# Kernel tuning notes

Hardware: AMD Instinct MI355X
Metric: run time of the kernel (lower is better)

## Reference

```python
"""One inference step (prompt group + sample group) of a hybrid decoder layer stack.

Per layer (parallel branches, Griffin-style gated merge):
  u = RMSNorm(x)
  z = u @ w_in  -> columns split into [q (16x64) | k (4x64) | v (4x64) | conformer GLU input (2*1024) | branch gates (2*1024)]
  branch A (Conformer conv module): GLU -> causal depthwise conv (width 31) -> LayerNorm over channels -> swish -> pointwise proj to D_MODEL
  branch B (sliding-window GQA, window 128, learned per-head sinks, QK RMS-norm, rotary theta 1e4 on full head dim),
           computed in banded 128-query blocks, heads projected to D_MODEL
  mixed = sigmoid(g_attn) * B + sigmoid(g_conv) * A ; h = x + mixed @ w_out
  h = h + (relu(RMSNorm(h) @ w_ff1))^2 @ w_ff2                  (squared-ReLU MLP)
  x = h + sigmoid(RMSNorm(h) @ w_ple_gate) * (p[i] @ w_ple)     (per-layer input embedding)

Inputs:
  x_prompt (BATCH, SEQ, D_MODEL), positions 0..SEQ-1
  x_sample (DEC_BATCH, DEC_SEQ, D_MODEL), positions PAST_LEN..PAST_LEN+DEC_SEQ-1
  cache_k, cache_v (DEPTH, DEC_BATCH, min(WINDOW, PAST_LEN), N_KV_HEADS, HEAD_DIM): last window rows of
      normalised+rotated keys / values (positions PAST_LEN-WB..PAST_LEN-1)
  state_conv (DEPTH, DEC_BATCH, CONV_W-1, C_CONV): last 30 GLU-output rows feeding the depthwise conv
  p_prompt (DEPTH, BATCH, SEQ, D_PLE), p_sample (DEPTH, DEC_BATCH, DEC_SEQ, D_PLE)
  weights stacked with a leading DEPTH axis.
Output tuple:
  (y_prompt (BATCH, SEQ, D_MODEL), y_sample (DEC_BATCH, DEC_SEQ, D_MODEL),
   new_k_prompt, new_v_prompt (DEPTH, BATCH, WINDOW, N_KV_HEADS, HEAD_DIM),
   new_conv_prompt (DEPTH, BATCH, CONV_W-1, C_CONV),
   new_k_sample, new_v_sample (DEPTH, DEC_BATCH, WB, N_KV_HEADS, HEAD_DIM),
   new_conv_sample (DEPTH, DEC_BATCH, CONV_W-1, C_CONV))
"""
import jax, jax.numpy as jnp
from jax import lax

D_MODEL = 1024
BATCH = 4
SEQ = 8192
DEPTH = 1
DEC_BATCH = 128
DEC_SEQ = 1
PAST_LEN = 16384

N_HEADS = 16
N_KV_HEADS = 4
HEAD_DIM = 64
GROUP = N_HEADS // N_KV_HEADS
WINDOW = 128
BLOCK = WINDOW
ROPE_THETA = 10000.0
C_CONV = D_MODEL
CONV_W = 31
D_FF = 4 * D_MODEL
D_PLE = 256
EPS = 1e-6
NEG = -1e30
Q_W = N_HEADS * HEAD_DIM
KV_W = N_KV_HEADS * HEAD_DIM
D_IN = Q_W + 2 * KV_W + 2 * C_CONV + 2 * D_MODEL


def rmsnorm(x, g):
    xf = x.astype(jnp.float32)
    y = xf * lax.rsqrt(jnp.mean(xf * xf, axis=-1, keepdims=True) + EPS)
    return (y * g.astype(jnp.float32)).astype(x.dtype)


def layernorm(x, g, b):
    xf = x.astype(jnp.float32)
    mu = jnp.mean(xf, axis=-1, keepdims=True)
    var = jnp.mean(jnp.square(xf - mu), axis=-1, keepdims=True)
    y = (xf - mu) * lax.rsqrt(var + EPS) * g.astype(jnp.float32) + b.astype(jnp.float32)
    return y.astype(x.dtype)


def rope(x, pos):
    half = HEAD_DIM // 2
    inv = jnp.power(jnp.float32(ROPE_THETA), -jnp.arange(half, dtype=jnp.float32) / half)
    ang = pos.astype(jnp.float32)[:, None] * inv[None, :]
    cos = jnp.cos(ang)[None, :, None, :]
    sin = jnp.sin(ang)[None, :, None, :]
    xf = x.astype(jnp.float32)
    x1, x2 = xf[..., :half], xf[..., half:]
    return jnp.concatenate([x1 * cos - x2 * sin, x2 * cos + x1 * sin], axis=-1).astype(x.dtype)


def sink_attention(q, k, v, mask, sinks):
    s = jnp.einsum('bnqhgd,bnkhd->bnhgqk', q, k, preferred_element_type=jnp.float32) * (HEAD_DIM ** -0.5)
    s = jnp.where(mask[None, :, None, None], s, NEG)
    sk = sinks.astype(jnp.float32).reshape(N_KV_HEADS, GROUP)[None, None, :, :, None, None]
    m = jnp.maximum(jnp.max(s, axis=-1, keepdims=True), sk)
    e = jnp.exp(s - m)
    den = jnp.sum(e, axis=-1, keepdims=True) + jnp.exp(sk - m)
    pr = (e / den).astype(v.dtype)
    return jnp.einsum('bnhgqk,bnkhd->bnqhgd', pr, v)


def branch_inputs(x, pos, lp):
    B, T = x.shape[0], x.shape[1]
    u = rmsnorm(x, lp['ln1'])
    z = u @ lp['w_in']
    q, k, v, glu, gts = jnp.split(z, [Q_W, Q_W + KV_W, Q_W + 2 * KV_W, Q_W + 2 * KV_W + 2 * C_CONV], axis=-1)
    q = rope(rmsnorm(q.reshape(B, T, N_HEADS, HEAD_DIM), lp['q_norm']), pos)
    k = rope(rmsnorm(k.reshape(B, T, N_KV_HEADS, HEAD_DIM), lp['k_norm']), pos)
    v = v.reshape(B, T, N_KV_HEADS, HEAD_DIM)
    glu = glu + lp['b_glu']
    a = glu[..., :C_CONV] * jax.nn.sigmoid(glu[..., C_CONV:])
    return q, k, v, a, gts


def conv_branch(a_hist, lp):
    y = lax.conv_general_dilated(a_hist, lp['conv_dw'][:, None, :], (1,), 'VALID',
                                 dimension_numbers=('NWC', 'WIO', 'NWC'),
                                 feature_group_count=C_CONV) + lp['conv_dw_b']
    y = jax.nn.silu(layernorm(y, lp['conv_ln_g'], lp['conv_ln_b']))
    return y @ lp['w_conv_out'] + lp['b_conv_out']


def finish(x, attn_o, conv_o, gts, p, lp):
    g_attn, g_conv = jnp.split(gts, 2, axis=-1)
    mixed = jax.nn.sigmoid(g_attn) * (attn_o @ lp['w_o_attn']) + jax.nn.sigmoid(g_conv) * conv_o
    h = x + mixed @ lp['w_out']
    h = h + jnp.square(jax.nn.relu(rmsnorm(h, lp['ln2']) @ lp['w_ff1'])) @ lp['w_ff2']
    gate = jax.nn.sigmoid(rmsnorm(h, lp['ln_ple']) @ lp['w_ple_gate'])
    return h + gate * (p @ lp['w_ple'])


def prompt_layer(x, p, lp):
    B, S = x.shape[0], x.shape[1]
    pos = jnp.arange(S, dtype=jnp.int32)
    q, k, v, a, gts = branch_inputs(x, pos, lp)
    nb = S // BLOCK
    qb = q.reshape(B, nb, BLOCK, N_KV_HEADS, GROUP, HEAD_DIM)
    kb = k.reshape(B, nb, BLOCK, N_KV_HEADS, HEAD_DIM)
    vb = v.reshape(B, nb, BLOCK, N_KV_HEADS, HEAD_DIM)
    shift = ((0, 0), (1, 0), (0, 0), (0, 0), (0, 0))
    kc = jnp.concatenate([jnp.pad(kb[:, :-1], shift), kb], axis=2)
    vc = jnp.concatenate([jnp.pad(vb[:, :-1], shift), vb], axis=2)
    i = jnp.arange(BLOCK)[:, None]
    j = jnp.arange(2 * BLOCK)[None, :]
    rel = i - j + BLOCK
    band = (rel >= 0) & (rel < WINDOW)
    mask = band[None] & ((jnp.arange(nb)[:, None, None] > 0) | (j[None] >= BLOCK))
    attn_o = sink_attention(qb, kc, vc, mask, lp['sinks']).reshape(B, S, Q_W)
    a_hist = jnp.pad(a, ((0, 0), (CONV_W - 1, 0), (0, 0)))
    conv_o = conv_branch(a_hist, lp)
    y = finish(x, attn_o, conv_o, gts, p, lp)
    wb = min(WINDOW, S)
    return y, k[:, S - wb:], v[:, S - wb:], a[:, S - (CONV_W - 1):]


def sample_layer(x, p, ck, cv, cs, lp):
    Bd, T = x.shape[0], x.shape[1]
    wb = ck.shape[1]
    pos = PAST_LEN + jnp.arange(T, dtype=jnp.int32)
    q, k, v, a, gts = branch_inputs(x, pos, lp)
    kc = jnp.concatenate([ck.astype(k.dtype), k], axis=1)
    vc = jnp.concatenate([cv.astype(v.dtype), v], axis=1)
    kpos = PAST_LEN - wb + jnp.arange(wb + T, dtype=jnp.int32)
    rel = pos[:, None] - kpos[None, :]
    mask = ((rel >= 0) & (rel < WINDOW) & (kpos[None, :] >= 0))[None]
    qb = q.reshape(Bd, 1, T, N_KV_HEADS, GROUP, HEAD_DIM)
    attn_o = sink_attention(qb, kc[:, None], vc[:, None], mask, lp['sinks']).reshape(Bd, T, Q_W)
    a_hist = jnp.concatenate([cs.astype(a.dtype), a], axis=1)
    conv_o = conv_branch(a_hist, lp)
    y = finish(x, attn_o, conv_o, gts, p, lp)
    return y, kc[:, T:], vc[:, T:], a_hist[:, T:]


def setup_inputs(seed: int = 0) -> dict:
    key = jax.random.key(seed)
    ks = iter(jax.random.split(key, 40))
    f32 = jnp.float32

    def nrm(shape, scale):
        return jax.random.normal(next(ks), shape, f32) * scale

    L = DEPTH
    wb = min(WINDOW, PAST_LEN)
    return {
        "x_prompt": nrm((BATCH, SEQ, D_MODEL), 1.0),
        "x_sample": nrm((DEC_BATCH, DEC_SEQ, D_MODEL), 1.0),
        "cache_k": nrm((L, DEC_BATCH, wb, N_KV_HEADS, HEAD_DIM), 1.0),
        "cache_v": nrm((L, DEC_BATCH, wb, N_KV_HEADS, HEAD_DIM), 1.0),
        "state_conv": nrm((L, DEC_BATCH, CONV_W - 1, C_CONV), 0.5),
        "p_prompt": nrm((L, BATCH, SEQ, D_PLE), 1.0),
        "p_sample": nrm((L, DEC_BATCH, DEC_SEQ, D_PLE), 1.0),
        "ln1": 1.0 + nrm((L, D_MODEL), 0.02),
        "w_in": nrm((L, D_MODEL, D_IN), D_MODEL ** -0.5),
        "b_glu": nrm((L, 2 * C_CONV), 0.02),
        "q_norm": 1.0 + nrm((L, HEAD_DIM), 0.02),
        "k_norm": 1.0 + nrm((L, HEAD_DIM), 0.02),
        "sinks": nrm((L, N_HEADS), 0.5),
        "w_o_attn": nrm((L, Q_W, D_MODEL), Q_W ** -0.5),
        "conv_dw": nrm((L, CONV_W, C_CONV), CONV_W ** -0.5),
        "conv_dw_b": nrm((L, C_CONV), 0.02),
        "conv_ln_g": 1.0 + nrm((L, C_CONV), 0.02),
        "conv_ln_b": nrm((L, C_CONV), 0.02),
        "w_conv_out": nrm((L, C_CONV, D_MODEL), C_CONV ** -0.5),
        "b_conv_out": nrm((L, D_MODEL), 0.02),
        "w_out": nrm((L, D_MODEL, D_MODEL), D_MODEL ** -0.5),
        "ln2": 1.0 + nrm((L, D_MODEL), 0.02),
        "w_ff1": nrm((L, D_MODEL, D_FF), D_MODEL ** -0.5),
        "w_ff2": nrm((L, D_FF, D_MODEL), D_FF ** -0.5),
        "ln_ple": 1.0 + nrm((L, D_MODEL), 0.02),
        "w_ple_gate": nrm((L, D_MODEL, D_MODEL), D_MODEL ** -0.5),
        "w_ple": nrm((L, D_PLE, D_MODEL), D_PLE ** -0.5),
    }


def reference(x_prompt, x_sample, cache_k, cache_v, state_conv, p_prompt, p_sample,
              ln1, w_in, b_glu, q_norm, k_norm, sinks, w_o_attn, conv_dw, conv_dw_b,
              conv_ln_g, conv_ln_b, w_conv_out, b_conv_out, w_out, ln2, w_ff1, w_ff2,
              ln_ple, w_ple_gate, w_ple):
    xp, xs = x_prompt, x_sample
    kp_l, vp_l, cp_l, ks_l, vs_l, cs_l = [], [], [], [], [], []
    for i in range(DEPTH):
        lp = dict(ln1=ln1[i], w_in=w_in[i], b_glu=b_glu[i], q_norm=q_norm[i], k_norm=k_norm[i],
                  sinks=sinks[i], w_o_attn=w_o_attn[i], conv_dw=conv_dw[i], conv_dw_b=conv_dw_b[i],
                  conv_ln_g=conv_ln_g[i], conv_ln_b=conv_ln_b[i], w_conv_out=w_conv_out[i],
                  b_conv_out=b_conv_out[i], w_out=w_out[i], ln2=ln2[i], w_ff1=w_ff1[i],
                  w_ff2=w_ff2[i], ln_ple=ln_ple[i], w_ple_gate=w_ple_gate[i], w_ple=w_ple[i])
        xp, kp, vp, cp = prompt_layer(xp, p_prompt[i], lp)
        xs, ks_, vs_, cs_ = sample_layer(xs, p_sample[i], cache_k[i], cache_v[i], state_conv[i], lp)
        kp_l.append(kp); vp_l.append(vp); cp_l.append(cp)
        ks_l.append(ks_); vs_l.append(vs_); cs_l.append(cs_)
    new_k_prompt = jnp.stack(kp_l)
    new_v_prompt = jnp.stack(vp_l)
    new_conv_prompt = jnp.stack(cp_l)
    new_k_sample = jnp.stack(ks_l)
    new_v_sample = jnp.stack(vs_l)
    new_conv_sample = jnp.stack(cs_l)
    return (xp, xs, new_k_prompt, new_v_prompt, new_conv_prompt, new_k_sample, new_v_sample, new_conv_sample)
```

## Files before the change

kernel.hip:

```cpp
#include <hip/hip_runtime.h>
#include <hip/hip_cooperative_groups.h>
#include <cstdio>
#include <cstdint>
namespace cg = cooperative_groups;

#define LAS __attribute__((address_space(3)))
typedef unsigned short bf16_t;
typedef short bf16x8 __attribute__((ext_vector_type(8)));
typedef float f32x4 __attribute__((ext_vector_type(4)));
typedef float f32x2 __attribute__((ext_vector_type(2)));
typedef float f32x16 __attribute__((ext_vector_type(16)));
typedef unsigned u32x4 __attribute__((ext_vector_type(4)));
typedef unsigned u32x2 __attribute__((ext_vector_type(2)));

constexpr int SEQ = 8192, NBATCH = 4, MP = NBATCH * SEQ, NS = 128, MT = MP + NS, DM = 1024, DIN = 5632, DFF = 4096, DPLE = 256;
constexpr float EPS = 1e-6f, LOG2E = 1.4426950408889634f, QSCALE = 0.125f * 1.4426950408889634f, NEGBIG = -1e30f;

typedef __bf16 bf16x2_t __attribute__((ext_vector_type(2)));
__device__ __forceinline__ unsigned cvt_pk_bf16(float lo, float hi) { const f32x2 v = {lo, hi}; return __builtin_bit_cast(unsigned, __builtin_convertvector(v, bf16x2_t)); }
__device__ __forceinline__ float fsigmoid(float x) { return __builtin_amdgcn_rcpf(1.f + __builtin_amdgcn_exp2f(-LOG2E * x)); }
__device__ __forceinline__ float bf_lo(unsigned w) { return __uint_as_float(w << 16); }
__device__ __forceinline__ float bf_hi(unsigned w) { return __uint_as_float(w & 0xffff0000u); }
__device__ __forceinline__ float wave_sum(float v) {
#pragma unroll
// ... 17 lines not shown
    if (pn == 5) return 1280 + j;
    if (pn < 14) return 1536 + 1024 * bj + 128 * (pn - 6) + (j & 127);
    return 3584 + 1024 * bj + 128 * (pn - 14) + (j & 127);
}

namespace pg8 {
constexpr int BM = 256, BK = 64, HALF = 128, HTB = HALF * BK * 2, STAGE_BYTES = 8 * HTB, NXCD = 8, WGM = 4;
__host__ __device__ __forceinline__ int lds_byte(int r, int c) { const int st = (r >> 4) * 2 + (c >> 5), rr = r & 15, cc = c & 31, ob = rr * 64 + cc * 2; return st * 1024 + (ob ^ (((ob >> 9) & 1) << 5)); }
__host__ __device__ __forceinline__ void stage_rc(int b, int& R, int& C) { const int st = b / 1024, sb = b % 1024, swz = sb ^ (((sb >> 9) & 1) << 5); R = (st >> 1) * 16 + swz / 64; C = (st & 1) * 32 + (swz % 64) / 2; }
__host__ __device__ __forceinline__ int perm32(int rho) { const int n = rho >> 4, i = rho & 15; return 8 * (i >> 2) + 4 * n + (i & 3); }

struct Unit { int pm, pn; };
struct Gemm { const bf16_t* A; const bf16_t* Bt; int lda, ldb; int M, N, K; };

struct StaticOrder {
    int nM, nN, nwg, G, c;
    __host__ __device__ void init(int M, int N, int G_, int c_) { nM = M / BM; nN = N / BM; nwg = nM * nN; G = G_; c = c_; }
    __host__ __device__ bool next(int i, Unit& u) const {
        const long L = (long)i * G + c; if (L >= nwg) return false;
        int wgid = (int)L; { const int q = nwg / NXCD, r = nwg % NXCD, xcd = wgid % NXCD, off = wgid / NXCD; wgid = (xcd < r ? xcd * (q + 1) : r * (q + 1) + (xcd - r) * q) + off; }
        const int nig = WGM * nN, gid = wgid / nig, fm = gid * WGM, gsz = (nM - fm) < WGM ? (nM - fm) : WGM;
        u.pm = fm + ((wgid % nig) % gsz); u.pn = (wgid % nig) / gsz; return true;
    }
};

template <class Epi, bool DUAL = false>
__device__ __forceinline__ void gemm_phase(LAS unsigned char* lds, const Gemm g, const StaticOrder& S, const Epi& E, const Gemm g1 = Gemm{}) {
    int tid_ = threadIdx.x; asm volatile("" : "+v"(tid_));
    const int tid = tid_, wid = __builtin_amdgcn_readfirstlane(tid >> 6), lane = tid & 63, wr = wid >> 2, wc = wid & 3, fr = lane & 15, fq = lane >> 4;
    unsigned voffA[2], voffB[2];
#pragma unroll
    for (int i = 0; i < 2; ++i) { int R, C; stage_rc(tid * 16 + i * 8192, R, C); const int Rb = (R & ~31) + perm32(R & 31);
        voffA[i] = (unsigned)(R * g.lda + C) * 2u; voffB[i] = (unsigned)(Rb * g.ldb + C) * 2u; }
    const size_t kstep = (size_t)(BK * 2);
    const size_t hsA = (size_t)HALF * g.lda * 2, hsB = (size_t)HALF * g.ldb * 2;
    const size_t tsA = 2 * hsA, tsB = 2 * hsB;
    const unsigned ldsw = (unsigned)wid * 1024u;
// ... 194 lines not shown
                    *(u32x4*)(gates + (size_t)row * DM + c0) = w;
                }
        }
    }
};

struct EpiMix {
    static constexpr int HOOK_T = 16;
    const unsigned short* gates; const float* bco; bf16_t* mixed;
    __device__ __forceinline__ void mid(AccT& acc, const pg8::Unit& u, int wr, int wc, int fr, int fq) const {
        asm volatile("" : "+v"(fr), "+v"(fq));
        const int row0 = u.pm * 256 + wr * 64 + fr;
        f32x4 bb[2][2];
#pragma unroll
        for (int bj = 0; bj < 2; ++bj) { const int col = u.pn * 256 + 128 * bj + 32 * wc + 8 * fq; bb[bj][0] = *(const f32x4*)(bco + col); bb[bj][1] = *(const f32x4*)(bco + col + 4); }
#pragma unroll
        for (int ai = 0; ai < 2; ++ai) {
            u32x4 r[4][2];
#pragma unroll
            for (int m = 0; m < 4; ++m)
#pragma unroll
                for (int bj = 0; bj < 2; ++bj) r[m][bj] = *(const u32x4*)(gates + (size_t)(row0 + ai * 128 + m * 16) * DM + u.pn * 256 + 128 * bj + 32 * wc + 8 * fq);
            asm volatile("" ::: "memory");
#pragma unroll
            for (int m = 0; m < 4; ++m)
#pragma unroll
                for (int bj = 0; bj < 2; ++bj) { const u32x4 q = r[m][bj]; const unsigned w[4] = {q.x, q.y, q.z, q.w};
#pragma unroll
                    for (int e2 = 0; e2 < 4; ++e2) {
                        const float a0 = (float)(w[e2] & 0xffu), c0 = (float)((w[e2] >> 8) & 0xffu), a1 = (float)((w[e2] >> 16) & 0xffu), c1 = (float)(w[e2] >> 24);
                        ACC_E(acc, ai, bj, m, 2 * e2) = ACC_E(acc, ai, bj, m, 2 * e2) * (a0 * __builtin_amdgcn_rcpf(c0)) + bb[bj][(2 * e2) >> 2][(2 * e2) & 3];
                        ACC_E(acc, ai, bj, m, 2 * e2 + 1) = ACC_E(acc, ai, bj, m, 2 * e2 + 1) * (a1 * __builtin_amdgcn_rcpf(c1)) + bb[bj][(2 * e2 + 1) >> 2][(2 * e2 + 1) & 3]; } }
            asm volatile("" ::: "memory");
        }
    }
    __device__ __forceinline__ void operator()(const AccT& acc, const pg8::Unit& u, int wr, int wc, int fr, int fq, int which) const {
        asm volatile("" : "+v"(fr), "+v"(fq));
        const int row0 = u.pm * 256 + wr * 64 + fr;
        u32x4 s[4][2], pk[4][2];
#pragma unroll
        for (int ai = 0; ai < 2; ++ai) {
#pragma unroll
            for (int m = 0; m < 4; ++m)
#pragma unroll
                for (int bj = 0; bj < 2; ++bj) s[m][bj] = __builtin_nontemporal_load((const u32x4*)(gates + (size_t)(row0 + ai * 128 + m * 16) * DM + u.pn * 256 + 128 * bj + 32 * wc + 8 * fq));
            asm volatile("" ::: "memory");
            if (ai == 1) {
#pragma unroll
                for (int m = 0; m < 4; ++m)
#pragma unroll
                    for (int bj = 0; bj < 2; ++bj) *(u32x4*)(mixed + (size_t)(row0 + m * 16) * DM + u.pn * 256 + 128 * bj + 32 * wc + 8 * fq) = pk[m][bj];
                asm volatile("" ::: "memory");
            }
#pragma unroll
            for (int m = 0; m < 4; ++m)
#pragma unroll
                for (int bj = 0; bj < 2; ++bj) { const u32x4 q = s[m][bj]; const unsigned w[4] = {q.x, q.y, q.z, q.w}; float o[8];
#pragma unroll
                    for (int e2 = 0; e2 < 4; ++e2) {
                        const float c0 = (float)((w[e2] >> 8) & 0xffu) * (1.f / 255.f), c1 = (float)(w[e2] >> 24) * (1.f / 255.f);
                        o[2 * e2] = ACC_E(acc, ai, bj, m, 2 * e2) * c0; o[2 * e2 + 1] = ACC_E(acc, ai, bj, m, 2 * e2 + 1) * c1; }
                    pk[m][bj] = pack8(o); }
        }
#pragma unroll
        for (int m = 0; m < 4; ++m)
#pragma unroll
            for (int bj = 0; bj < 2; ++bj) *(u32x4*)(mixed + (size_t)(row0 + 128 + m * 16) * DM + u.pn * 256 + 128 * bj + 32 * wc + 8 * fq) = pk[m][bj];
    }
};

template <bool XREC> struct EpiResB {
    static constexpr int HOOK_T = 0;
    bf16_t* hs; float* rss; const float* xinv; const float* ln1;
    __device__ __forceinline__ void operator()(const AccT& acc, const pg8::Unit& u, int wr, int wc, int fr, int fq, int which) const {
        asm volatile("" : "+v"(fr), "+v"(fq));
        const int row0 = u.pm * 256 + wr * 64 + fr;
        u32x4 hv[4][2], pk[4][2]; float rsc[4], sq[4];
#pragma unroll
        for (int ai = 0; ai < 2; ++ai) {
#pragma unroll
            for (int m = 0; m < 4; ++m) { const int row = row0 + ai * 128 + m * 16; rsc[m] = XREC ? xinv[row] : 1.f;
#pragma unroll
// ... 41 lines not shown
        for (int ai = 0; ai < 2; ++ai)
#pragma unroll
            for (int m = 0; m < 4; ++m) {
                const int row = row0 + ai * 128 + m * 16; const float rs = rsqrtf(ss[ai][m] * (1.f / DM) + EPS);
#pragma unroll
                for (int bj = 0; bj < 2; ++bj) { float o[8];
#pragma unroll
                    for (int e = 0; e < 8; ++e) { const float t = fmaxf(ACC_E(acc, ai, bj, m, e) * rs, 0.f); o[e] = t * t; }
                    __builtin_nontemporal_store(pack8(o), (u32x4*)(f + (size_t)row * DFF + u.pn * 256 + 128 * bj + 32 * wc + 8 * fq)); }
            }
    }
};
struct EpiGate2 {
    static constexpr int HOOK_T = 0;
    const float* rss; const bf16_t* h2; float* y;
    __device__ __forceinline__ void operator()(const AccT& acc, const pg8::Unit& u, int wr, int wc, int fr, int fq, int which) const {
        asm volatile("" : "+v"(fr), "+v"(fq));
        const int row0 = u.pm * 256 + wr * 64 + fr;
        if (which == 0) {
            float ss[2][4];
#pragma unroll
            for (int ai = 0; ai < 2; ++ai)
#pragma unroll
                for (int m = 0; m < 4; ++m) ss[ai][m] = rss[row0 + ai * 128 + m * 16];
            asm volatile("" ::: "memory");
#pragma unroll
            for (int ai = 0; ai < 2; ++ai)
#pragma unroll
                for (int m = 0; m < 4; ++m) {
                    const int row = row0 + ai * 128 + m * 16; const float rs = rsqrtf(ss[ai][m] * (1.f / DM) + EPS);
#pragma unroll
                    for (int bj = 0; bj < 2; ++bj) { const size_t off = (size_t)row * DM + u.pn * 256 + 128 * bj + 32 * wc + 8 * fq; float o[8];
#pragma unroll
                        for (int e = 0; e < 8; ++e) o[e] = fsigmoid(ACC_E(acc, ai, bj, m, e) * rs) * 255.f + 0.5f;
                        u32x2 w; w.x = (unsigned)o[0] | ((unsigned)o[1] << 8) | ((unsigned)o[2] << 16) | ((unsigned)o[3] << 24); w.y = (unsigned)o[4] | ((unsigned)o[5] << 8) | ((unsigned)o[6] << 16) | ((unsigned)o[7] << 24);
                        *(u32x2*)(y + off) = w; }
                }
        } else {
#pragma unroll
            for (int ai = 0; ai < 2; ++ai) {
                u32x4 hb[4][2]; u32x2 gb[4][2];
#pragma unroll
                for (int m = 0; m < 4; ++m)
#pragma unroll
                    for (int bj = 0; bj < 2; ++bj) { const size_t off = (size_t)(row0 + ai * 128 + m * 16) * DM + u.pn * 256 + 128 * bj + 32 * wc + 8 * fq;
                        hb[m][bj] = *(const u32x4*)(h2 + off); gb[m][bj] = *(const u32x2*)(y + off); }
                asm volatile("" ::: "memory");
#pragma unroll
                for (int m = 0; m < 4; ++m)
#pragma unroll
                    for (int bj = 0; bj < 2; ++bj) { const u32x4 hq = hb[m][bj]; const u32x2 gq = gb[m][bj]; const size_t off = (size_t)(row0 + ai * 128 + m * 16) * DM + u.pn * 256 + 128 * bj + 32 * wc + 8 * fq;
                        const float h[8] = {bf_lo(hq.x), bf_hi(hq.x), bf_lo(hq.y), bf_hi(hq.y), bf_lo(hq.z), bf_hi(hq.z), bf_lo(hq.w), bf_hi(hq.w)};
                        const float gt[8] = {(float)(gq.x & 0xffu) * (1.f / 255.f), (float)((gq.x >> 8) & 0xffu) * (1.f / 255.f), (float)((gq.x >> 16) & 0xffu) * (1.f / 255.f), (float)(gq.x >> 24) * (1.f / 255.f),
                                             (float)(gq.y & 0xffu) * (1.f / 255.f), (float)((gq.y >> 8) & 0xffu) * (1.f / 255.f), (float)((gq.y >> 16) & 0xffu) * (1.f / 255.f), (float)(gq.y >> 24) * (1.f / 255.f)};
                        f32x4 o0, o1;
#pragma unroll
                        for (int e = 0; e < 4; ++e) { o0[e] = h[e] + gt[e] * ACC_E(acc, ai, bj, m, e); o1[e] = h[e + 4] + gt[e + 4] * ACC_E(acc, ai, bj, m, e + 4); }
                        *(f32x4*)(y + off) = o0; *(f32x4*)(y + off + 4) = o1; }
                asm volatile("" ::: "memory");
            }
        }
    }
};

struct MiniPart { const bf16_t* A; int lda; const bf16_t* Bt; int ldb; int K; };
__device__ __forceinline__ int crow(int r, int hi) { return (r & 3) + 8 * (r >> 2) + 4 * hi; }
template <int NP, class Epi>
__device__ __forceinline__ void mini_gemm(LAS unsigned char* lds, const MiniPart p0, const MiniPart p1, int N, const Epi& E, int blk, int G, int jlo = 0, int jhi = 1 << 20) {
    int tid_ = threadIdx.x; asm volatile("" : "+v"(tid_));
    const int tid = tid_, wave = __builtin_amdgcn_readfirstlane(tid >> 6), lane = tid & 63, i32 = lane & 31, hi = lane >> 5;
    LAS float* red = (LAS float*)lds;
    const int nitems = 4 * (N >> 5);
    for (int j = jlo, item = blk + jlo * G; j < jhi && item < nitems; ++j, item += G) {
        const int rt = item & 3, ct = item >> 2;
        f32x16 acc[NP];
// ... 77 lines not shown
constexpr size_t WS_F = WS_BIG;
constexpr size_t WS_END = 487 * MiB;
static_assert(WS_RSS2_S + 16 * 1024 <= WS_U && WS_U + (size_t)MT * DM * 2 <= WS_WPLE && WS_WPLE + 2 * MiB <= WS_BIG && WS_PB + (size_t)MT * DM * 2 <= WS_END, "ws map");
constexpr size_t OUT_Y = 0, OUT_YS = (size_t)MP * DM, OUT_NK = OUT_YS + (size_t)NS * DM, OUT_NV = OUT_NK + 4 * 128 * 256, OUT_NC = OUT_NV + 4 * 128 * 256,
                 OUT_NKS = OUT_NC + 4 * 30 * DM, OUT_NVS = OUT_NKS + (size_t)NS * 128 * 256, OUT_NCS = OUT_NVS + (size_t)NS * 128 * 256, OUT_END = OUT_NCS + (size_t)NS * 30 * DM;

constexpr int RING_BYTES = 131072, LDS_BYTES = 147456;

struct Args { const float* in[27]; float* out; unsigned char* ws; int ph_lo, ph_hi; };
typedef const __attribute__((address_space(4))) Args* ArgsP;
__device__ __forceinline__ ArgsP kargs() { ArgsP p = (ArgsP)__builtin_amdgcn_kernarg_segment_ptr(); asm volatile("" : "+s"(p)); return p; }
enum { I_XP = 0, I_XS, I_CK, I_CV, I_SC, I_PP, I_PS, I_LN1, I_WIN, I_BGLU, I_QN, I_KN, I_SINKS, I_WOA, I_CDW, I_CDWB, I_CLNG, I_CLNB, I_WCO, I_BCO, I_WOUT, I_LN2, I_WFF1, I_WFF2, I_LNPLE, I_WPG, I_WPLE };

__device__ __forceinline__ unsigned f2bf(float f) { unsigned u = __float_as_uint(f); return (u + 0x7fffu + ((u >> 16) & 1u)) >> 16; }
__device__ __forceinline__ unsigned pk2(float lo, float hi) { return f2bf(lo) | (f2bf(hi) << 16); }
__device__ __forceinline__ void p0_transpose_item(const float* W, int N, int src_col0, int k0, const float* ksc, bf16_t* WT, int ldk, int dst_row0, int dst_k0, LAS float* scr, int lane) {
    float tv[32];
#pragma unroll
    for (int i = 0; i < 32; ++i) { const int kk = 2 * i + (lane >> 5); tv[i] = __builtin_nontemporal_load(&W[(size_t)(k0 + kk) * N + src_col0 + (lane & 31)]); }
    if (ksc) {
#pragma unroll
        for (int i = 0; i < 32; ++i) tv[i] *= ksc[k0 + 2 * i + (lane >> 5)];
    }
#pragma unroll
    for (int i = 0; i < 32; ++i) scr[(2 * i + (lane >> 5)) * 33 + (lane & 31)] = tv[i];
    asm volatile("s_waitcnt lgkmcnt(0)" ::: "memory");
    const int c = lane & 7;
#pragma unroll
    for (int j = 0; j < 4; ++j) { const int n = (lane >> 3) + 8 * j; const LAS float* s = scr + (8 * c) * 33 + n;
        u32x4 o; o.x = pk2(s[0 * 33], s[1 * 33]); o.y = pk2(s[2 * 33], s[3 * 33]); o.z = pk2(s[4 * 33], s[5 * 33]); o.w = pk2(s[6 * 33], s[7 * 33]);
        *(u32x4*)(WT + (size_t)(dst_row0 + n) * ldk + dst_k0 + k0 + 8 * c) = o; }
    asm volatile("s_waitcnt lgkmcnt(0)" ::: "memory");
}

template <int PART> __device__ __forceinline__ void phase0(LAS unsigned char* lds, int blk, int G) {
    const ArgsP ap = kargs();
    int tid_ = threadIdx.x; asm volatile("" : "+v"(tid_));
    const int tid = tid_, wave = __builtin_amdgcn_readfirstlane(tid >> 6), lane = tid & 63;
    unsigned char* ws = ap->ws;
    LAS float* scr = (LAS float*)(lds + wave * 16384);
    const int gw = blk * 8 + wave, NGW = G * 8;
    bf16_t* Win_t = (bf16_t*)(ws + WS_WIN); bf16_t* Woc_t = (bf16_t*)(ws + WS_WOC); bf16_t* Wout_t = (bf16_t*)(ws + WS_WOUT); bf16_t* Wff1_t = (bf16_t*)(ws + WS_WFF1);
    bf16_t* Wff2_t = (bf16_t*)(ws + WS_WFF2); bf16_t* Wpg_t = (bf16_t*)(ws + WS_WPG); bf16_t* Wple_t = (bf16_t*)(ws + WS_WPLE);
    constexpr int NITEMS = 2816 + 512 * 3 + 2048 * 2 + 512 + 128;
    constexpr int IT_LO = PART == 0 ? 0 : 2816, IT_HI = PART == 0 ? 2816 : NITEMS;
    for (int it0 = IT_LO + gw; it0 < IT_HI; it0 += NGW) {
        int it = it0;
        if (it < 2816) { const int kb = it / 176, nb = it % 176; p0_transpose_item(ap->in[I_WIN], DIN, perm_in(32 * nb), 64 * kb, ap->in[I_LN1], Win_t, DM, 32 * nb, 0, scr, lane); continue; } it -= 2816;
        if (it < 512) { const int kb = it >> 5, nb = it & 31; p0_transpose_item(ap->in[I_WOA], DM, 32 * nb, 64 * kb, nullptr, Woc_t, 2048, 32 * nb, 0, scr, lane); continue; } it -= 512;
        if (it < 512) { const int kb = it >> 5, nb = it & 31; p0_transpose_item(ap->in[I_WCO], DM, 32 * nb, 64 * kb, nullptr, Woc_t, 2048, 32 * nb, 1024, scr, lane); continue; } it -= 512;
        if (it < 512) { const int kb = it >> 5, nb = it & 31; p0_transpose_item(ap->in[I_WOUT], DM, 32 * nb, 64 * kb, nullptr, Wout_t, DM, 32 * nb, 0, scr, lane); continue; } it -= 512;
        if (it < 2048) { const int kb = it >> 7, nb = it & 127; p0_transpose_item(ap->in[I_WFF1], DFF, 32 * nb, 64 * kb, ap->in[I_LN2], Wff1_t, DM, 32 * nb, 0, scr, lane); continue; } it -= 2048;
        if (it < 2048) { const int kb = it >> 5, nb = it & 31; p0_transpose_item(ap->in[I_WFF2], DM, 32 * nb, 64 * kb, nullptr, Wff2_t, DFF, 32 * nb, 0, scr, lane); continue; } it -= 2048;
        if (it < 512) { const int kb = it >> 5, nb = it & 31; p0_transpose_item(ap->in[I_WPG], DM, 32 * nb, 64 * kb, ap->in[I_LNPLE], Wpg_t, DM, 32 * nb, 0, scr, lane); continue; } it -= 512;
        { const int kb = it >> 5, nb = it & 31; p0_transpose_item(ap->in[I_WPLE], DM, 32 * nb, 64 * kb, nullptr, Wple_t, DM, 32 * nb, 0, scr, lane); }
    }
    bf16_t* U = (bf16_t*)(ws + WS_U);
    if constexpr (PART == 0)
    for (int m0 = gw * 4; m0 < MT; m0 += NGW * 4) {
        f32x4 v[4][4];
#pragma unroll
        for (int r = 0; r < 4; ++r) { const int m = m0 + r; const f32x4* xr = (const f32x4*)(m < MP ? ap->in[I_XP] + (size_t)m * DM : ap->in[I_XS] + (size_t)(m - MP) * DM);
#pragma unroll
            for (int j = 0; j < 4; ++j) v[r][j] = __builtin_nontemporal_load(&xr[lane + 64 * j]); }
#pragma unroll
        for (int r = 0; r < 4; ++r) { const int m = m0 + r; float ss = 0.f;
#pragma unroll
            for (int j = 0; j < 4; ++j) ss += (v[r][j][0] * v[r][j][0] + v[r][j][1] * v[r][j][1]) + (v[r][j][2] * v[r][j][2] + v[r][j][3] * v[r][j][3]);
            const float ms = wave_sum(ss) * (1.f / DM) + EPS; const float rs = rsqrtf(ms);
            if (lane == 0) ((float*)(ws + WS_XINV))[m] = sqrtf(ms);
            u32x2* o = (u32x2*)(U + (size_t)m * DM);
#pragma unroll
            for (int j = 0; j < 4; ++j) { u32x2 w; w.x = pk2(v[r][j][0] * rs, v[r][j][1] * rs); w.y = pk2(v[r][j][2] * rs, v[r][j][3] * rs); o[lane + 64 * j] = w; } }
    }
    bf16_t* PB = (bf16_t*)(ws + WS_PB);
    if constexpr (PART == 1)
    for (int m0 = gw * 8; m0 < MT; m0 += NGW * 8) {
        f32x4 v[8];
#pragma unroll
        for (int r = 0; r < 8; ++r) { const int m = m0 + r; const f32x4* pr = (const f32x4*)(m < MP ? ap->in[I_PP] + (size_t)m * DPLE : ap->in[I_PS] + (size_t)(m - MP) * DPLE); v[r] = __builtin_nontemporal_load(&pr[lane]); }
#pragma unroll
        for (int r = 0; r < 8; ++r) { u32x2 w; w.x = pk2(v[r][0], v[r][1]); w.y = pk2(v[r][2], v[r][3]); ((u32x2*)(PB + (size_t)(m0 + r) * DM))[lane] = w; }
    }
    f32x2* rope = (f32x2*)(ws + WS_ROPE);
    if constexpr (PART == 0)
    for (int idx = blk * 512 + tid; idx < 8193 * 32; idx += G * 512) {
        const int pr = idx >> 5, f = idx & 31; const int pos = pr < SEQ ? pr : 16384;
        double invd = 1.0; for (int i = 0; i < f; ++i) invd *= 0.74989420933245582730;
        const float invf = (float)invd; const float ang = (float)pos * invf;
        const double x = (double)ang; const double n = rint(x * 0.63661977236758134308);
        double r = fma(-n, 1.57079632679489655800, x); r = fma(-n, 6.12323399573676603587e-17, r);
        const double r2 = r * r;
        const double sp = r * (1.0 + r2 * (-1.0 / 6 + r2 * (1.0 / 120 + r2 * (-1.0 / 5040 + r2 * (1.0 / 362880 + r2 * (-1.0 / 39916800 + r2 * (1.0 / 6227020800.0)))))));
        const double cp = 1.0 + r2 * (-0.5 + r2 * (1.0 / 24 + r2 * (-1.0 / 720 + r2 * (1.0 / 40320 + r2 * (-1.0 / 3628800 + r2 * (1.0 / 479001600 + r2 * (-1.0 / 87178291200.0)))))));
        const int q = ((int)n) & 3;
        const double c = (q == 0) ? cp : (q == 1) ? -sp : (q == 2) ? -cp : sp;
        const double s = (q == 0) ? sp : (q == 1) ? cp : (q == 2) ? -sp : -cp;
// ... 4 lines not shown
struct P2Ctx { const bf16_t *q, *k, *v, *a; bf16_t* aoyc; const float* sinks; };

typedef short v4i16_t __attribute__((ext_vector_type(4)));
struct AttnPre { u32x4 k[3], v[3]; bf16x8 q[4]; };
__device__ __forceinline__ void attn_load(const P2Ctx& c, int unit, AttnPre& P, int tid, int wave, int lane) {
    const int kvh = unit & 3, qblk = (unit >> 2) & 127, b = unit >> 9; const int t0 = qblk * 64;
#pragma unroll
    for (int it = 0; it < 3; ++it) {
        const int ci = tid + it * 512; const int key = ci >> 3, ch = ci & 7; const int t = t0 - 128 + key;
        P.k[it] = (u32x4){0u, 0u, 0u, 0u}; P.v[it] = (u32x4){0u, 0u, 0u, 0u};
        if (t >= 0) { const size_t ro = (size_t)(b * SEQ + t) * 256 + kvh * 64 + ch * 8; P.k[it] = __builtin_nontemporal_load((const u32x4*)(c.k + ro)); P.v[it] = __builtin_nontemporal_load((const u32x4*)(c.v + ro)); }
    }
    const int g = wave & 3, s = wave >> 2, head = kvh * 4 + g, q = lane & 31, hi = lane >> 5;
    const size_t qrow = (size_t)b * SEQ + t0 + 32 * s + q;
#pragma unroll
    for (int ks = 0; ks < 4; ++ks) P.q[ks] = __builtin_nontemporal_load((const bf16x8*)(c.q + qrow * DM + head * 64 + ks * 16 + hi * 8));
}
__device__ __forceinline__ void attn_stage(const AttnPre& P, LAS unsigned char* buf, int tid) {
    LAS unsigned char* Ks = buf; LAS unsigned char* Vt = buf + 27648;
#pragma unroll
    for (int it = 0; it < 3; ++it) {
        const int ci = tid + it * 512; const int key = ci >> 3, ch = ci & 7;
        *(LAS u32x4*)(Ks + key * 144 + ch * 16) = P.k[it];
        *(LAS u32x4*)(Vt + key * 144 + ch * 16) = P.v[it];
    }
}
__device__ __forceinline__ void attn_compute(const P2Ctx& c, int unit, const bf16x8 (&qf)[4], const LAS unsigned char* buf, int wave, int lane) {
    const int kvh = unit & 3, qblk = (unit >> 2) & 127, b = unit >> 9; const int t0 = qblk * 64;
    const LAS unsigned char* Ks = buf; const LAS unsigned char* Vt = buf + 27648;
    const int g = wave & 3, s = wave >> 2, head = kvh * 4 + g, q = lane & 31, hi = lane >> 5;
    const size_t qrow = (size_t)b * SEQ + t0 + 32 * s + q;
// ... 323 lines not shown
        pg8::Gemm g{U, (const bf16_t*)(ws + WS_WIN), DM, DM, MP, DIN, DM}; pg8::StaticOrder S; S.init(MP, DIN, G, blk);
        EpiIn E; E.q = (bf16_t*)(ws + WS_Q); E.k = (bf16_t*)(ws + WS_K); E.v = (bf16_t*)(ws + WS_V); E.a = (bf16_t*)(ws + WS_A); E.gates = (unsigned short*)(ws + WS_RR);
        E.qn = ap->in[I_QN]; E.kn = ap->in[I_KN]; E.bglu = ap->in[I_BGLU]; E.rope = (const f32x2*)(ws + WS_ROPE);
        E.out_nk = ap->out + OUT_NK; E.out_nv = ap->out + OUT_NV; E.out_nc = ap->out + OUT_NC;
        MiniPart p{U + (size_t)MP * DM, DM, (const bf16_t*)(ws + WS_WIN), DM, DM}; MEpiZ ME{(float*)(ws + WS_ZS)};
        const int nj = blk < 4 * (DIN >> 5) ? (4 * (DIN >> 5) - blk + G - 1) / G : 0, npre = (nj * (blk & 3) + 1) / 3;
        mini_gemm<1>(lds, p, p, DIN, ME, blk, G, 0, npre);
        pg8::gemm_phase(lds, g, S, E);
        mini_gemm<1>(lds, p, p, DIN, ME, blk, G, npre, nj);
    }
    SEAM(1);
    if (IN(2)) REP(2) { if (blk & 1) p2_attn(lds, blk, G); p2_conv(lds, blk, G); if (!(blk & 1)) p2_attn(lds, blk, G); phase0<1>(lds, blk, G); __syncthreads(); }
    SEAM(2);
    if (IN(3)) REP(3) {
        const ArgsP ap = kargs(); unsigned char* ws = ap->ws; bf16_t* U = (bf16_t*)(ws + WS_U);
        pg8::Gemm g{(const bf16_t*)(ap->out + OUT_Y), (const bf16_t*)(ws + WS_WOC), 2048, 2048, MP, DM, 2048}; pg8::StaticOrder S; S.init(MP, DM, G, blk);
        EpiMix E{(const unsigned short*)(ws + WS_RR), ap->in[I_BCO], (bf16_t*)(ws + WS_MIXED)};
        MiniPart p0{(const bf16_t*)(ws + WS_AOYC_S), 2048, (const bf16_t*)(ws + WS_WOC), 2048, DM};
        MiniPart p1{(const bf16_t*)(ws + WS_AOYC_S) + DM, 2048, (const bf16_t*)(ws + WS_WOC) + DM, 2048, DM};
        MEpiMix ME{(const float*)(ws + WS_ZS), ap->in[I_BCO], (bf16_t*)(ws + WS_MIX_S)};
        mini_gemm<2>(lds, p0, p1, DM, ME, mb_pre, G);
        pg8::gemm_phase(lds, g, S, E);
        mini_gemm<2>(lds, p0, p1, DM, ME, mb_post, G);
    }
    SEAM(3);
    if (IN(4)) REP(4) {
        const ArgsP ap = kargs(); unsigned char* ws = ap->ws; bf16_t* U = (bf16_t*)(ws + WS_U);
        pg8::Gemm g{(const bf16_t*)(ws + WS_MIXED), (const bf16_t*)(ws + WS_WOUT), DM, DM, MP, DM, DM}; pg8::StaticOrder S; S.init(MP, DM, G, blk);
        EpiResB<true> E{U, (float*)(ws + WS_RSS1), (const float*)(ws + WS_XINV), ap->in[I_LN1]};
        MiniPart p{(const bf16_t*)(ws + WS_MIX_S), DM, (const bf16_t*)(ws + WS_WOUT), DM, DM};
        MEpiRes ME{ap->in[I_XS], ap->out + OUT_YS, (bf16_t*)(ws + WS_HB_S), (float*)(ws + WS_RSS1_S)};
// ... 69 lines not shown
```

Baseline: 1.321 ms.

## Tune epilogue memory traffic: hoist gate loads, keep gates in registers, NT stores

Reverses the M-tile order in the mixing GEMM phase, likely so it revisits rows the previous phase left in cache. Hoists all gate loads in the mix epilogue to the top and writes outputs directly instead of through a deferred pack buffer. In the final gate epilogue, the quantized gates stay in registers between the two epilogue calls instead of a global round trip, and the residual loads are double-buffered. Weight transposes and PLE packing use nontemporal stores, and Q loads become regular loads. These changes raise register pressure and depend on the epilogue object persisting across calls.

```diff
diff --git a/kernel.hip b/kernel.hip
--- a/kernel.hip
+++ b/kernel.hip
@@ -55,13 +55,13 @@
 struct Gemm { const bf16_t* A; const bf16_t* Bt; int lda, ldb; int M, N, K; };
 
 struct StaticOrder {
-    int nM, nN, nwg, G, c;
+    int nM, nN, nwg, G, c; bool rev = false;
     __host__ __device__ void init(int M, int N, int G_, int c_) { nM = M / BM; nN = N / BM; nwg = nM * nN; G = G_; c = c_; }
     __host__ __device__ bool next(int i, Unit& u) const {
         const long L = (long)i * G + c; if (L >= nwg) return false;
         int wgid = (int)L; { const int q = nwg / NXCD, r = nwg % NXCD, xcd = wgid % NXCD, off = wgid / NXCD; wgid = (xcd < r ? xcd * (q + 1) : r * (q + 1) + (xcd - r) * q) + off; }
         const int nig = WGM * nN, gid = wgid / nig, fm = gid * WGM, gsz = (nM - fm) < WGM ? (nM - fm) : WGM;
-        u.pm = fm + ((wgid % nig) % gsz); u.pn = (wgid % nig) / gsz; return true;
+        u.pm = fm + ((wgid % nig) % gsz); u.pn = (wgid % nig) / gsz; if (rev) u.pm = nM - 1 - u.pm; return true;
     }
 };
 
@@ -286,18 +286,20 @@
         f32x4 bb[2][2];
 #pragma unroll
         for (int bj = 0; bj < 2; ++bj) { const int col = u.pn * 256 + 128 * bj + 32 * wc + 8 * fq; bb[bj][0] = *(const f32x4*)(bco + col); bb[bj][1] = *(const f32x4*)(bco + col + 4); }
+        u32x4 r2[2][4][2];
+#pragma unroll
+        for (int ai = 0; ai < 2; ++ai)
+#pragma unroll
+            for (int m = 0; m < 4; ++m)
+#pragma unroll
+                for (int bj = 0; bj < 2; ++bj) r2[ai][m][bj] = *(const u32x4*)(gates + (size_t)(row0 + ai * 128 + m * 16) * DM + u.pn * 256 + 128 * bj + 32 * wc + 8 * fq);
+        asm volatile("" ::: "memory");
 #pragma unroll
         for (int ai = 0; ai < 2; ++ai) {
-            u32x4 r[4][2];
 #pragma unroll
             for (int m = 0; m < 4; ++m)
 #pragma unroll
-                for (int bj = 0; bj < 2; ++bj) r[m][bj] = *(const u32x4*)(gates + (size_t)(row0 + ai * 128 + m * 16) * DM + u.pn * 256 + 128 * bj + 32 * wc + 8 * fq);
-            asm volatile("" ::: "memory");
-#pragma unroll
-            for (int m = 0; m < 4; ++m)
-#pragma unroll
-                for (int bj = 0; bj < 2; ++bj) { const u32x4 q = r[m][bj]; const unsigned w[4] = {q.x, q.y, q.z, q.w};
+                for (int bj = 0; bj < 2; ++bj) { const u32x4 q = r2[ai][m][bj]; const unsigned w[4] = {q.x, q.y, q.z, q.w};
 #pragma unroll
                     for (int e2 = 0; e2 < 4; ++e2) {
                         const float a0 = (float)(w[e2] & 0xffu), c0 = (float)((w[e2] >> 8) & 0xffu), a1 = (float)((w[e2] >> 16) & 0xffu), c1 = (float)(w[e2] >> 24);
@@ -309,35 +311,27 @@
     __device__ __forceinline__ void operator()(const AccT& acc, const pg8::Unit& u, int wr, int wc, int fr, int fq, int which) const {
         asm volatile("" : "+v"(fr), "+v"(fq));
         const int row0 = u.pm * 256 + wr * 64 + fr;
-        u32x4 s[4][2], pk[4][2];
+        u32x4 s2[2][4][2];
+#pragma unroll
+        for (int ai = 0; ai < 2; ++ai)
+#pragma unroll
+            for (int m = 0; m < 4; ++m)
+#pragma unroll
+                for (int bj = 0; bj < 2; ++bj) s2[ai][m][bj] = __builtin_nontemporal_load((const u32x4*)(gates + (size_t)(row0 + ai * 128 + m * 16) * DM + u.pn * 256 + 128 * bj + 32 * wc + 8 * fq));
+        asm volatile("" ::: "memory");
 #pragma unroll
         for (int ai = 0; ai < 2; ++ai) {
 #pragma unroll
             for (int m = 0; m < 4; ++m)
 #pragma unroll
-                for (int bj = 0; bj < 2; ++bj) s[m][bj] = __builtin_nontemporal_load((const u32x4*)(gates + (size_t)(row0 + ai * 128 + m * 16) * DM + u.pn * 256 + 128 * bj + 32 * wc + 8 * fq));
-            asm volatile("" ::: "memory");
-            if (ai == 1) {
-#pragma unroll
-                for (int m = 0; m < 4; ++m)
-#pragma unroll
-                    for (int bj = 0; bj < 2; ++bj) *(u32x4*)(mixed + (size_t)(row0 + m * 16) * DM + u.pn * 256 + 128 * bj + 32 * wc + 8 * fq) = pk[m][bj];
-                asm volatile("" ::: "memory");
-            }
-#pragma unroll
-            for (int m = 0; m < 4; ++m)
-#pragma unroll
-                for (int bj = 0; bj < 2; ++bj) { const u32x4 q = s[m][bj]; const unsigned w[4] = {q.x, q.y, q.z, q.w}; float o[8];
+                for (int bj = 0; bj < 2; ++bj) { const u32x4 q = s2[ai][m][bj]; const unsigned w[4] = {q.x, q.y, q.z, q.w}; float o[8];
 #pragma unroll
                     for (int e2 = 0; e2 < 4; ++e2) {
                         const float c0 = (float)((w[e2] >> 8) & 0xffu) * (1.f / 255.f), c1 = (float)(w[e2] >> 24) * (1.f / 255.f);
                         o[2 * e2] = ACC_E(acc, ai, bj, m, 2 * e2) * c0; o[2 * e2 + 1] = ACC_E(acc, ai, bj, m, 2 * e2 + 1) * c1; }
-                    pk[m][bj] = pack8(o); }
-        }
-#pragma unroll
-        for (int m = 0; m < 4; ++m)
-#pragma unroll
-            for (int bj = 0; bj < 2; ++bj) *(u32x4*)(mixed + (size_t)(row0 + 128 + m * 16) * DM + u.pn * 256 + 128 * bj + 32 * wc + 8 * fq) = pk[m][bj];
+                    *(u32x4*)(mixed + (size_t)(row0 + ai * 128 + m * 16) * DM + u.pn * 256 + 128 * bj + 32 * wc + 8 * fq) = pack8(o); }
+            asm volatile("" ::: "memory");
+        }
     }
 };
 
@@ -409,6 +403,8 @@
 struct EpiGate2 {
     static constexpr int HOOK_T = 0;
     const float* rss; const bf16_t* h2; float* y;
+    __device__ __forceinline__ EpiGate2(const float* r_, const bf16_t* h_, float* y_) : rss(r_), h2(h_), y(y_) {}
+    mutable u32x2 gst[2][4][2];
     __device__ __forceinline__ void operator()(const AccT& acc, const pg8::Unit& u, int wr, int wc, int fr, int fq, int which) const {
         asm volatile("" : "+v"(fr), "+v"(fq));
         const int row0 = u.pm * 256 + wr * 64 + fr;
@@ -429,31 +425,30 @@
 #pragma unroll
                         for (int e = 0; e < 8; ++e) o[e] = fsigmoid(ACC_E(acc, ai, bj, m, e) * rs) * 255.f + 0.5f;
                         u32x2 w; w.x = (unsigned)o[0] | ((unsigned)o[1] << 8) | ((unsigned)o[2] << 16) | ((unsigned)o[3] << 24); w.y = (unsigned)o[4] | ((unsigned)o[5] << 8) | ((unsigned)o[6] << 16) | ((unsigned)o[7] << 24);
-                        *(u32x2*)(y + off) = w; }
+                        (void)off; gst[ai][m][bj] = w; }
                 }
         } else {
-#pragma unroll
-            for (int ai = 0; ai < 2; ++ai) {
-                u32x4 hb[4][2]; u32x2 gb[4][2];
-#pragma unroll
-                for (int m = 0; m < 4; ++m)
-#pragma unroll
-                    for (int bj = 0; bj < 2; ++bj) { const size_t off = (size_t)(row0 + ai * 128 + m * 16) * DM + u.pn * 256 + 128 * bj + 32 * wc + 8 * fq;
-                        hb[m][bj] = *(const u32x4*)(h2 + off); gb[m][bj] = *(const u32x2*)(y + off); }
+            u32x4 hb[2][2];
+#define EG2_LOAD(s_, buf_) do { _Pragma("unroll") for (int bj = 0; bj < 2; ++bj) { \
+                const size_t off_ = (size_t)(row0 + ((s_) >> 2) * 128 + ((s_) & 3) * 16) * DM + u.pn * 256 + 128 * bj + 32 * wc + 8 * fq; hb[buf_][bj] = *(const u32x4*)(h2 + off_); } } while (0)
+            EG2_LOAD(0, 0);
+#pragma unroll
+            for (int s = 0; s < 8; ++s) {
+                const int ai = s >> 2, m = s & 3;
+                if (s < 7) EG2_LOAD(s + 1, (s + 1) & 1);
                 asm volatile("" ::: "memory");
 #pragma unroll
-                for (int m = 0; m < 4; ++m)
-#pragma unroll
-                    for (int bj = 0; bj < 2; ++bj) { const u32x4 hq = hb[m][bj]; const u32x2 gq = gb[m][bj]; const size_t off = (size_t)(row0 + ai * 128 + m * 16) * DM + u.pn * 256 + 128 * bj + 32 * wc + 8 * fq;
-                        const float h[8] = {bf_lo(hq.x), bf_hi(hq.x), bf_lo(hq.y), bf_hi(hq.y), bf_lo(hq.z), bf_hi(hq.z), bf_lo(hq.w), bf_hi(hq.w)};
-                        const float gt[8] = {(float)(gq.x & 0xffu) * (1.f / 255.f), (float)((gq.x >> 8) & 0xffu) * (1.f / 255.f), (float)((gq.x >> 16) & 0xffu) * (1.f / 255.f), (float)(gq.x >> 24) * (1.f / 255.f),
-                                             (float)(gq.y & 0xffu) * (1.f / 255.f), (float)((gq.y >> 8) & 0xffu) * (1.f / 255.f), (float)((gq.y >> 16) & 0xffu) * (1.f / 255.f), (float)(gq.y >> 24) * (1.f / 255.f)};
-                        f32x4 o0, o1;
-#pragma unroll
-                        for (int e = 0; e < 4; ++e) { o0[e] = h[e] + gt[e] * ACC_E(acc, ai, bj, m, e); o1[e] = h[e + 4] + gt[e + 4] * ACC_E(acc, ai, bj, m, e + 4); }
-                        *(f32x4*)(y + off) = o0; *(f32x4*)(y + off + 4) = o1; }
+                for (int bj = 0; bj < 2; ++bj) { const u32x4 hq = hb[s & 1][bj]; const u32x2 gq = gst[ai][m][bj]; const size_t off = (size_t)(row0 + ai * 128 + m * 16) * DM + u.pn * 256 + 128 * bj + 32 * wc + 8 * fq;
+                    const float h[8] = {bf_lo(hq.x), bf_hi(hq.x), bf_lo(hq.y), bf_hi(hq.y), bf_lo(hq.z), bf_hi(hq.z), bf_lo(hq.w), bf_hi(hq.w)};
+                    const float gt[8] = {(float)(gq.x & 0xffu) * (1.f / 255.f), (float)((gq.x >> 8) & 0xffu) * (1.f / 255.f), (float)((gq.x >> 16) & 0xffu) * (1.f / 255.f), (float)(gq.x >> 24) * (1.f / 255.f),
+                                         (float)(gq.y & 0xffu) * (1.f / 255.f), (float)((gq.y >> 8) & 0xffu) * (1.f / 255.f), (float)((gq.y >> 16) & 0xffu) * (1.f / 255.f), (float)(gq.y >> 24) * (1.f / 255.f)};
+                    f32x4 o0, o1;
+#pragma unroll
+                    for (int e = 0; e < 4; ++e) { o0[e] = h[e] + gt[e] * ACC_E(acc, ai, bj, m, e); o1[e] = h[e + 4] + gt[e + 4] * ACC_E(acc, ai, bj, m, e + 4); }
+                    *(f32x4*)(y + off) = o0; *(f32x4*)(y + off + 4) = o1; }
                 asm volatile("" ::: "memory");
             }
+#undef EG2_LOAD
         }
     }
 };
@@ -561,7 +556,7 @@
 
 __device__ __forceinline__ unsigned f2bf(float f) { unsigned u = __float_as_uint(f); return (u + 0x7fffu + ((u >> 16) & 1u)) >> 16; }
 __device__ __forceinline__ unsigned pk2(float lo, float hi) { return f2bf(lo) | (f2bf(hi) << 16); }
-__device__ __forceinline__ void p0_transpose_item(const float* W, int N, int src_col0, int k0, const float* ksc, bf16_t* WT, int ldk, int dst_row0, int dst_k0, LAS float* scr, int lane) {
+template <bool NTS = false> __device__ __forceinline__ void p0_transpose_item(const float* W, int N, int src_col0, int k0, const float* ksc, bf16_t* WT, int ldk, int dst_row0, int dst_k0, LAS float* scr, int lane) {
     float tv[32];
 #pragma unroll
     for (int i = 0; i < 32; ++i) { const int kk = 2 * i + (lane >> 5); tv[i] = __builtin_nontemporal_load(&W[(size_t)(k0 + kk) * N + src_col0 + (lane & 31)]); }
@@ -576,7 +571,7 @@
 #pragma unroll
     for (int j = 0; j < 4; ++j) { const int n = (lane >> 3) + 8 * j; const LAS float* s = scr + (8 * c) * 33 + n;
         u32x4 o; o.x = pk2(s[0 * 33], s[1 * 33]); o.y = pk2(s[2 * 33], s[3 * 33]); o.z = pk2(s[4 * 33], s[5 * 33]); o.w = pk2(s[6 * 33], s[7 * 33]);
-        *(u32x4*)(WT + (size_t)(dst_row0 + n) * ldk + dst_k0 + k0 + 8 * c) = o; }
+        if constexpr (NTS) __builtin_nontemporal_store(o, (u32x4*)(WT + (size_t)(dst_row0 + n) * ldk + dst_k0 + k0 + 8 * c)); else *(u32x4*)(WT + (size_t)(dst_row0 + n) * ldk + dst_k0 + k0 + 8 * c) = o; }
     asm volatile("s_waitcnt lgkmcnt(0)" ::: "memory");
 }
 
@@ -597,10 +592,10 @@
         if (it < 512) { const int kb = it >> 5, nb = it & 31; p0_transpose_item(ap->in[I_WOA], DM, 32 * nb, 64 * kb, nullptr, Woc_t, 2048, 32 * nb, 0, scr, lane); continue; } it -= 512;
         if (it < 512) { const int kb = it >> 5, nb = it & 31; p0_transpose_item(ap->in[I_WCO], DM, 32 * nb, 64 * kb, nullptr, Woc_t, 2048, 32 * nb, 1024, scr, lane); continue; } it -= 512;
         if (it < 512) { const int kb = it >> 5, nb = it & 31; p0_transpose_item(ap->in[I_WOUT], DM, 32 * nb, 64 * kb, nullptr, Wout_t, DM, 32 * nb, 0, scr, lane); continue; } it -= 512;
-        if (it < 2048) { const int kb = it >> 7, nb = it & 127; p0_transpose_item(ap->in[I_WFF1], DFF, 32 * nb, 64 * kb, ap->in[I_LN2], Wff1_t, DM, 32 * nb, 0, scr, lane); continue; } it -= 2048;
-        if (it < 2048) { const int kb = it >> 5, nb = it & 31; p0_transpose_item(ap->in[I_WFF2], DM, 32 * nb, 64 * kb, nullptr, Wff2_t, DFF, 32 * nb, 0, scr, lane); continue; } it -= 2048;
-        if (it < 512) { const int kb = it >> 5, nb = it & 31; p0_transpose_item(ap->in[I_WPG], DM, 32 * nb, 64 * kb, ap->in[I_LNPLE], Wpg_t, DM, 32 * nb, 0, scr, lane); continue; } it -= 512;
-        { const int kb = it >> 5, nb = it & 31; p0_transpose_item(ap->in[I_WPLE], DM, 32 * nb, 64 * kb, nullptr, Wple_t, DM, 32 * nb, 0, scr, lane); }
+        if (it < 2048) { const int kb = it >> 7, nb = it & 127; p0_transpose_item<true>(ap->in[I_WFF1], DFF, 32 * nb, 64 * kb, ap->in[I_LN2], Wff1_t, DM, 32 * nb, 0, scr, lane); continue; } it -= 2048;
+        if (it < 2048) { const int kb = it >> 5, nb = it & 31; p0_transpose_item<true>(ap->in[I_WFF2], DM, 32 * nb, 64 * kb, nullptr, Wff2_t, DFF, 32 * nb, 0, scr, lane); continue; } it -= 2048;
+        if (it < 512) { const int kb = it >> 5, nb = it & 31; p0_transpose_item<true>(ap->in[I_WPG], DM, 32 * nb, 64 * kb, ap->in[I_LNPLE], Wpg_t, DM, 32 * nb, 0, scr, lane); continue; } it -= 512;
+        { const int kb = it >> 5, nb = it & 31; p0_transpose_item<true>(ap->in[I_WPLE], DM, 32 * nb, 64 * kb, nullptr, Wple_t, DM, 32 * nb, 0, scr, lane); }
     }
     bf16_t* U = (bf16_t*)(ws + WS_U);
     if constexpr (PART == 0)
@@ -627,7 +622,7 @@
 #pragma unroll
         for (int r = 0; r < 8; ++r) { const int m = m0 + r; const f32x4* pr = (const f32x4*)(m < MP ? ap->in[I_PP] + (size_t)m * DPLE : ap->in[I_PS] + (size_t)(m - MP) * DPLE); v[r] = __builtin_nontemporal_load(&pr[lane]); }
 #pragma unroll
-        for (int r = 0; r < 8; ++r) { u32x2 w; w.x = pk2(v[r][0], v[r][1]); w.y = pk2(v[r][2], v[r][3]); ((u32x2*)(PB + (size_t)(m0 + r) * DM))[lane] = w; }
+        for (int r = 0; r < 8; ++r) { u32x2 w; w.x = pk2(v[r][0], v[r][1]); w.y = pk2(v[r][2], v[r][3]); __builtin_nontemporal_store(w, (u32x2*)(PB + (size_t)(m0 + r) * DM) + lane); }
     }
     f32x2* rope = (f32x2*)(ws + WS_ROPE);
     if constexpr (PART == 0)
@@ -662,7 +657,7 @@
     const int g = wave & 3, s = wave >> 2, head = kvh * 4 + g, q = lane & 31, hi = lane >> 5;
     const size_t qrow = (size_t)b * SEQ + t0 + 32 * s + q;
 #pragma unroll
-    for (int ks = 0; ks < 4; ++ks) P.q[ks] = __builtin_nontemporal_load((const bf16x8*)(c.q + qrow * DM + head * 64 + ks * 16 + hi * 8));
+    for (int ks = 0; ks < 4; ++ks) P.q[ks] = *(const bf16x8*)(c.q + qrow * DM + head * 64 + ks * 16 + hi * 8);
 }
 __device__ __forceinline__ void attn_stage(const AttnPre& P, LAS unsigned char* buf, int tid) {
     LAS unsigned char* Ks = buf; LAS unsigned char* Vt = buf + 27648;
@@ -1016,7 +1011,7 @@
     SEAM(2);
     if (IN(3)) REP(3) {
         const ArgsP ap = kargs(); unsigned char* ws = ap->ws; bf16_t* U = (bf16_t*)(ws + WS_U);
-        pg8::Gemm g{(const bf16_t*)(ap->out + OUT_Y), (const bf16_t*)(ws + WS_WOC), 2048, 2048, MP, DM, 2048}; pg8::StaticOrder S; S.init(MP, DM, G, blk);
+        pg8::Gemm g{(const bf16_t*)(ap->out + OUT_Y), (const bf16_t*)(ws + WS_WOC), 2048, 2048, MP, DM, 2048}; pg8::StaticOrder S; S.init(MP, DM, G, blk); S.rev = true;
         EpiMix E{(const unsigned short*)(ws + WS_RR), ap->in[I_BCO], (bf16_t*)(ws + WS_MIXED)};
         MiniPart p0{(const bf16_t*)(ws + WS_AOYC_S), 2048, (const bf16_t*)(ws + WS_WOC), 2048, DM};
         MiniPart p1{(const bf16_t*)(ws + WS_AOYC_S) + DM, 2048, (const bf16_t*)(ws + WS_WOC) + DM, 2048, DM};
```

Result: faster. 1.279 ms (-3.1%).
